# Optimization experiments

Hardware: AMD Instinct MI355X
Metric: run time of the kernel (lower is better)

Reference implementation:

```python
import math
import jax, jax.numpy as jnp
from jax import lax

D_MODEL = 1024
BATCH = 8
SEQ = 8192
DEPTH = 1

GRID_W = 64
CTX_LEN = 256
MIX_WIDTH = D_MODEL
SSM_WIDTH = MIX_WIDTH // 2
SSM_GROUP = 16
SSM_GROUPS = SSM_WIDTH // SSM_GROUP
SSM_STATE = 64
ATTN_WIDTH = MIX_WIDTH - SSM_WIDTH
DIFF_HEADS = 4
DIFF_HEAD_DIM = ATTN_WIDTH // (2 * DIFF_HEADS)
ROT_FREQS = DIFF_HEAD_DIM // 4
ROPE_BASE = 10000.0
IN_WIDTH = SSM_WIDTH + 3 * ATTN_WIDTH
D_FF = 128 * ((8 * D_MODEL // 3 + 127) // 128)
Q_BLOCK = 128
N_MOD = 9
EPS = 1e-6


def rms_norm(x, g):
    xf = x.astype(jnp.float32)
    y = xf * lax.rsqrt(jnp.mean(xf * xf, axis=-1, keepdims=True) + EPS)
    return (y * g.astype(jnp.float32)).astype(x.dtype)


def adaln(h, g, mod, i):
    return rms_norm(h, g) * (1.0 + mod[:, :, 3 * i + 1]) + mod[:, :, 3 * i]


def swiglu(h, w_in, w_out):
    gate, up = jnp.split(h @ w_in, 2, axis=-1)
    return (jax.nn.silu(gate) * up) @ w_out


def axial_rope_tables(rows):
    row = jnp.repeat(jnp.arange(rows, dtype=jnp.float32), GRID_W)
    col = jnp.tile(jnp.arange(GRID_W, dtype=jnp.float32), rows)
    inv_freq = ROPE_BASE ** (-jnp.arange(ROT_FREQS, dtype=jnp.float32) / ROT_FREQS)
    ang = jnp.stack([row[:, None] * inv_freq, col[:, None] * inv_freq], axis=1)
    return jnp.cos(ang), jnp.sin(ang)


def apply_axial_rope(t, cos, sin):
    ts = t.astype(jnp.float32).reshape(*t.shape[:-1], 2, 2, ROT_FREQS)
    x1 = ts[..., 0, :]
    x2 = ts[..., 1, :]
    cb = cos[None, :, None, None]
    sb = sin[None, :, None, None]
    out = jnp.stack([x1 * cb - x2 * sb, x2 * cb + x1 * sb], axis=-2)
    return out.reshape(t.shape).astype(t.dtype)


def cmul(ar, ai, br, bi):
    return ar * br - ai * bi, ar * bi + ai * br


def zoh_discretise(a_re, a_im, log_dt, b_re, b_im):
    dt = jnp.exp(log_dt)[:, None]
    mag = jnp.exp(dt * a_re)
    abar_re = mag * jnp.cos(dt * a_im)
    abar_im = mag * jnp.sin(dt * a_im)
    zr = abar_re - 1.0
    zi = abar_im
    den = a_re * a_re + a_im * a_im
    coef_re = (zr * a_re + zi * a_im) / den
    coef_im = (zi * a_re - zr * a_im) / den
    bbar_re, bbar_im = cmul(coef_re[..., None], coef_im[..., None], b_re, b_im)
    return abar_re, abar_im, bbar_re, bbar_im


def diag_scan(abar_re, abar_im, bu_re, bu_im, reverse):
    length = bu_re.shape[1]
    a_re = jnp.broadcast_to(abar_re, (1, length) + abar_re.shape)
    a_im = jnp.broadcast_to(abar_im, (1, length) + abar_im.shape)

    def combine(e1, e2):
        a1r, a1i, b1r, b1i = e1
        a2r, a2i, b2r, b2i = e2
        ar, ai = cmul(a2r, a2i, a1r, a1i)
        br, bi = cmul(a2r, a2i, b1r, b1i)
        return ar, ai, br + b2r, bi + b2i

    return lax.associative_scan(combine, (a_re, a_im, bu_re, bu_im), axis=1, reverse=reverse)


def s5_readout(h_re, h_im, c_re, c_im):
    return jnp.einsum('blgp,ghp->blgh', h_re, c_re) - jnp.einsum('blgp,ghp->blgh', h_im, c_im)


def s5_bidirectional(u_lat, u_ctx, a_re, a_im, log_dt, b_re, b_im, c_re, c_im, d_skip,
                     w_glu, b_glu, with_ctx_out):
    f32 = jnp.float32
    out_dtype = u_lat.dtype
    u_lat = u_lat.astype(f32)
    u_ctx = u_ctx.astype(f32)
    d_skip = d_skip.astype(f32)
    y_lat = d_skip * u_lat
    y_ctx = d_skip * u_ctx if with_ctx_out else None
    for direction in range(2):
        reverse = direction == 1
        abr, abi, bbr, bbi = zoh_discretise(a_re[direction].astype(f32), a_im[direction].astype(f32),
                                            log_dt[direction].astype(f32),
                                            b_re[direction].astype(f32), b_im[direction].astype(f32))
        cr = c_re[direction].astype(f32)
        ci = c_im[direction].astype(f32)
        buc_r = jnp.einsum('blgh,gph->blgp', u_ctx, bbr)
        buc_i = jnp.einsum('blgh,gph->blgp', u_ctx, bbi)
        _, _, hc_r, hc_i = diag_scan(abr, abi, buc_r, buc_i, reverse)
        end = 0 if reverse else -1
        h0_r = hc_r[:, end][:, None]
        h0_i = hc_i[:, end][:, None]
        bul_r = jnp.einsum('blgh,gph->blgp', u_lat, bbr)
        bul_i = jnp.einsum('blgh,gph->blgp', u_lat, bbi)
        ap_r, ap_i, hl_r, hl_i = diag_scan(abr, abi, bul_r, bul_i, reverse)
        carry_r, carry_i = cmul(ap_r, ap_i, h0_r, h0_i)
        y_lat = y_lat + s5_readout(hl_r + carry_r, hl_i + carry_i, cr, ci)
        if with_ctx_out:
            y_ctx = y_ctx + s5_readout(hc_r, hc_i, cr, ci)

    def glu(y):
        g = jax.nn.gelu(y).reshape(*y.shape[:2], SSM_WIDTH)
        return g * jax.nn.sigmoid(g @ w_glu.astype(f32) + b_glu.astype(f32))

    out_ctx = glu(y_ctx).astype(out_dtype) if with_ctx_out else None
    return glu(y_lat).astype(out_dtype), out_ctx


def diff_softmax_attend(q, k, v, lam):
    s = jnp.einsum('bqhcd,bkhcd->bhcqk', q, k).astype(jnp.float32) * (DIFF_HEAD_DIM ** -0.5)
    p = jax.nn.softmax(s, axis=-1)
    p_diff = p[:, :, 0] - lam * p[:, :, 1]
    return jnp.einsum('bhqk,bkhe->bqhe', p_diff.astype(v.dtype), v)


def differential_attention(q_lat, k_lat, v_lat, q_ctx, k_ctx, v_ctx, lam_q, lam_k, subln_g,
                           lam_init, with_ctx_out):
    f32 = jnp.float32
    lam = (jnp.exp(jnp.sum(lam_q[0].astype(f32) * lam_k[0].astype(f32)))
           - jnp.exp(jnp.sum(lam_q[1].astype(f32) * lam_k[1].astype(f32))) + lam_init)
    B, L = q_lat.shape[:2]
    k_all = jnp.concatenate([k_lat, k_ctx], axis=1)
    v_all = jnp.concatenate([v_lat, v_ctx], axis=1)
    nb = L // Q_BLOCK
    q_blocks = q_lat.reshape(B, nb, Q_BLOCK, DIFF_HEADS, 2, DIFF_HEAD_DIM).swapaxes(0, 1)
    o = lax.map(lambda qb: diff_softmax_attend(qb, k_all, v_all, lam), q_blocks)
    o_lat = o.swapaxes(0, 1).reshape(B, L, DIFF_HEADS, 2 * DIFF_HEAD_DIM)

    def finish(out):
        return (rms_norm(out, subln_g) * (1.0 - lam_init)).reshape(*out.shape[:2], ATTN_WIDTH)

    out_ctx = finish(diff_softmax_attend(q_ctx, k_ctx, v_ctx, lam)) if with_ctx_out else None
    return finish(o_lat), out_ctx


def split_mixer_inputs(p):
    b, n, _ = p.shape
    o1 = SSM_WIDTH
    o2 = o1 + ATTN_WIDTH
    o3 = o2 + ATTN_WIDTH
    u = p[..., :o1].reshape(b, n, SSM_GROUPS, SSM_GROUP)
    q = p[..., o1:o2].reshape(b, n, DIFF_HEADS, 2, DIFF_HEAD_DIM)
    k = p[..., o2:o3].reshape(b, n, DIFF_HEADS, 2, DIFF_HEAD_DIM)
    v = p[..., o3:].reshape(b, n, DIFF_HEADS, 2 * DIFF_HEAD_DIM)
    return u, q, k, v


def hybrid_mixer(h_lat, h_ctx, cos, sin, w_in, w_out, a_re, a_im, log_dt, b_re, b_im, c_re, c_im,
                 d_skip, w_glu, b_glu, lam_q, lam_k, subln_g, lam_init, with_ctx_out):
    u_lat, q_lat, k_lat, v_lat = split_mixer_inputs(h_lat @ w_in)
    u_ctx, q_ctx, k_ctx, v_ctx = split_mixer_inputs(h_ctx @ w_in)
    q_lat = apply_axial_rope(q_lat, cos, sin)
    k_lat = apply_axial_rope(k_lat, cos, sin)
    s_lat, s_ctx = s5_bidirectional(u_lat, u_ctx, a_re, a_im, log_dt, b_re, b_im, c_re, c_im,
                                    d_skip, w_glu, b_glu, with_ctx_out)
    a_lat, a_ctx = differential_attention(q_lat, k_lat, v_lat, q_ctx, k_ctx, v_ctx, lam_q, lam_k,
                                          subln_g, lam_init, with_ctx_out)
    y_lat = jnp.concatenate([s_lat, a_lat], axis=-1) @ w_out
    y_ctx = jnp.concatenate([s_ctx, a_ctx], axis=-1) @ w_out if with_ctx_out else None
    return y_lat, y_ctx


def setup_inputs(seed: int = 0) -> dict:
    key = jax.random.key(seed)
    ks = jax.random.split(key, 26)
    f32 = jnp.float32
    nrm = lambda k, shape, s: jax.random.normal(k, shape, f32) * s
    D, G, P, H = D_MODEL, SSM_GROUPS, SSM_STATE, SSM_GROUP
    a_im0 = math.pi * jnp.arange(P, dtype=f32)
    log_lo, log_hi = math.log(0.001), math.log(0.1)
    return {
        'x': nrm(ks[0], (BATCH, SEQ, D), 1.0),
        'c': nrm(ks[1], (BATCH, D), 1.0),
        'ctx': nrm(ks[2], (BATCH, CTX_LEN, D), 1.0),
        'c_ctx': nrm(ks[3], (D,), 1.0),
        'w_mod': nrm(ks[4], (DEPTH, D, N_MOD * D), 0.5 * D ** -0.5),
        'b_mod': nrm(ks[5], (DEPTH, N_MOD * D), 0.02),
        'norm_g': 1.0 + nrm(ks[6], (DEPTH, 3, D), 0.02),
        'ffn_w_in': nrm(ks[7], (DEPTH, 2, D, 2 * D_FF), D ** -0.5),
        'ffn_w_out': nrm(ks[8], (DEPTH, 2, D_FF, D), D_FF ** -0.5),
        'w_in': nrm(ks[9], (DEPTH, D, IN_WIDTH), D ** -0.5),
        'w_out': nrm(ks[10], (DEPTH, MIX_WIDTH, D), MIX_WIDTH ** -0.5),
        'ssm_a_re': -0.5 + nrm(ks[11], (DEPTH, 2, G, P), 0.01),
        'ssm_a_im': a_im0 + nrm(ks[12], (DEPTH, 2, G, P), 0.01),
        'ssm_log_dt': log_lo + (log_hi - log_lo) * jax.random.uniform(ks[13], (DEPTH, 2, G), f32),
        'ssm_b_re': nrm(ks[14], (DEPTH, 2, G, P, H), (2 * H) ** -0.5),
        'ssm_b_im': nrm(ks[15], (DEPTH, 2, G, P, H), (2 * H) ** -0.5),
        'ssm_c_re': nrm(ks[16], (DEPTH, 2, G, H, P), (2 * P) ** -0.5),
        'ssm_c_im': nrm(ks[17], (DEPTH, 2, G, H, P), (2 * P) ** -0.5),
        'ssm_d': nrm(ks[18], (DEPTH, G, H), 1.0),
        'w_glu': nrm(ks[19], (DEPTH, SSM_WIDTH, SSM_WIDTH), SSM_WIDTH ** -0.5),
        'b_glu': nrm(ks[20], (DEPTH, SSM_WIDTH), 0.02),
        'lam_q': nrm(ks[21], (DEPTH, 2, DIFF_HEAD_DIM), 0.1),
        'lam_k': nrm(ks[22], (DEPTH, 2, DIFF_HEAD_DIM), 0.1),
        'subln_g': 1.0 + nrm(ks[23], (DEPTH, 2 * DIFF_HEAD_DIM), 0.02),
        'final_g': 1.0 + nrm(ks[24], (D,), 0.02),
    }


def reference(x, c, ctx, c_ctx, w_mod, b_mod, norm_g, ffn_w_in, ffn_w_out, w_in, w_out,
              ssm_a_re, ssm_a_im, ssm_log_dt, ssm_b_re, ssm_b_im, ssm_c_re, ssm_c_im, ssm_d,
              w_glu, b_glu, lam_q, lam_k, subln_g, final_g):
    B, L, _ = x.shape
    rows = L // GRID_W
    cos, sin = axial_rope_tables(rows)
    silu_c = jax.nn.silu(c)
    silu_cc = jax.nn.silu(c_ctx)
    for l in range(DEPTH):
        update_ctx = l < DEPTH - 1
        lam_init = 0.8 - 0.6 * math.exp(-0.3 * l)
        mod_lat = (silu_c @ w_mod[l] + b_mod[l]).reshape(B, 1, N_MOD, D_MODEL)
        mod_ctx = (silu_cc @ w_mod[l] + b_mod[l]).reshape(1, 1, N_MOD, D_MODEL)
        x = x + 0.5 * mod_lat[:, :, 2] * swiglu(adaln(x, norm_g[l, 0], mod_lat, 0),
                                                ffn_w_in[l, 0], ffn_w_out[l, 0])
        ctx = ctx + 0.5 * mod_ctx[:, :, 2] * swiglu(adaln(ctx, norm_g[l, 0], mod_ctx, 0),
                                                    ffn_w_in[l, 0], ffn_w_out[l, 0])
        y_lat, y_ctx = hybrid_mixer(adaln(x, norm_g[l, 1], mod_lat, 1),
                                    adaln(ctx, norm_g[l, 1], mod_ctx, 1),
                                    cos, sin, w_in[l], w_out[l], ssm_a_re[l], ssm_a_im[l],
                                    ssm_log_dt[l], ssm_b_re[l], ssm_b_im[l], ssm_c_re[l],
                                    ssm_c_im[l], ssm_d[l], w_glu[l], b_glu[l], lam_q[l], lam_k[l],
                                    subln_g[l], lam_init, update_ctx)
# ... rest of the reference not shown
```

## Files before the change

### kernel.hip

```cpp
#include <hip/hip_runtime.h>
#include <hip/hip_cooperative_groups.h>
#include <cstdio>
#include <cstdint>
namespace cg = cooperative_groups;
namespace pg8 {
#define PG8_LAS __attribute__((address_space(3)))
typedef unsigned short bf16_t;
typedef short bf16x8 __attribute__((ext_vector_type(8)));
typedef float f32x4 __attribute__((ext_vector_type(4)));
typedef unsigned u32x4 __attribute__((ext_vector_type(4)));
constexpr int BM = 256, BK = 64, HALF = 128, HTB = HALF * BK * 2  , STAGE_BYTES = 8 * HTB, NXCD = 8, WGM = 8;

__host__ __device__ __forceinline__ int lds_byte(int r, int c) { const int st = (r >> 4) * 2 + (c >> 5), rr = r & 15, cc = c & 31, ob = rr * 64 + cc * 2; return st * 1024 + (ob ^ (((ob >> 9) & 1) << 5)); }
__host__ __device__ __forceinline__ void stage_rc(int b, int& R, int& C) { const int st = b / 1024, sb = b % 1024, swz = sb ^ (((sb >> 9) & 1) << 5); R = (st >> 1) * 16 + swz / 64; C = (st & 1) * 32 + (swz % 64) / 2; }
__host__ __device__ __forceinline__ int perm32(int rho) { const int n = rho >> 4, i = rho & 15; return 8 * (i >> 2) + 4 * n + (i & 3); }

struct Unit { int pm, pn; };
struct Gemm { const bf16_t* A; const bf16_t* Bt; int M, N, K; };

__device__ __forceinline__ unsigned cvt_pk_bf16(float lo, float hi) { unsigned r; asm volatile("v_cvt_pk_bf16_f32 %0, %1, %2" : "=v"(r) : "v"(lo), "v"(hi)); return r; }
typedef float f32x2 __attribute__((ext_vector_type(2)));
typedef unsigned u32x2 __attribute__((ext_vector_type(2)));
constexpr int ROWS_B = 8448, TILES_B = 33, NROWS = 8 * ROWS_B;

// ... 263 lines not shown
            PG8_WAIT_V(6); PG8_BAR; PG8_MMA(1, 1, At, B1); PG8_BAR;
            }
        }
        if constexpr (ALIGN_EPI) { if (wr == 0) PG8_BAR; }
        if constexpr (!Epi::AFTER_DRAIN) { E(acc, cur, wr, wc, fr, fq); S.done(cur); }
        if (!has_next) break;
#pragma unroll
        for (int a = 0; a < 2; ++a)
#pragma unroll
            for (int b = 0; b < 2; ++b)
#pragma unroll
                for (int m = 0; m < 4; ++m)
#pragma unroll
                    for (int n = 0; n < 2; ++n) acc[a][b][m][n] = (f32x4){0.f, 0.f, 0.f, 0.f};
        cur = nxt; cA = nA; cB = nB; ++ui;
        if constexpr (ALIGN_EPI) { if (wr == 1) PG8_BAR; }
    }
    PG8_WAIT_V(0);
    if constexpr (!ALIGN_EPI) { if (wr == 0) PG8_BAR; }
    PG8_BAR;
    if constexpr (Epi::AFTER_DRAIN) { E.fused(acc, cur, wr, wc, fr, fq, lds, wid, lane); S.done(cur); }
#undef PG8_SA
#undef PG8_SB
#undef PG8_STAGE
#undef PG8_LDA
#undef PG8_LDB
#undef PG8_MMA
#undef PG8_WAIT_V
#undef PG8_WAIT_L
#undef PG8_BAR
#undef PG8_SCHED
}
}

namespace attn {
typedef unsigned short bf16_t;
using bf16x8 = __attribute__((ext_vector_type(8))) short;
using s16x4  = __attribute__((ext_vector_type(4))) short;
using f32x16 = __attribute__((ext_vector_type(16))) float;
using u32x4  = __attribute__((ext_vector_type(4))) unsigned;
constexpr int NW = 8, QBLK = 32, KVBLK = 64;
constexpr float QSCALE = 0.125f * 1.4426950408889634f;
constexpr int LDQ = 512, LDK = 512, LDV = 512, LDO = 512;
constexpr int SHM_V = KVBLK * 128 * 2, SHM_K = KVBLK * 64 * 2, SHM_ATTN = 2 * SHM_V + 2 * SHM_K + NW * 64 * 4;
#define KSWZ64(row, colB) ((row) * 128 + ((colB) ^ ((((row) >> 1) & 7) << 4)))
#define SBAR() __builtin_amdgcn_sched_barrier(0)
__device__ __forceinline__ int crow(int r, int hi) { return (r & 3) + 8 * (r >> 2) + 4 * hi; }
__device__ __forceinline__ unsigned cvtpk(float lo, float hi) { unsigned r; asm volatile("v_cvt_pk_bf16_f32 %0, %1, %2" : "=v"(r) : "v"(lo), "v"(hi)); return r; }
constexpr float THR2 = 11.5f;
template <bool FIRST, bool GUARD>
__device__ __forceinline__ void partialSM(f32x16& p0, f32x16& p1, float& m_reg, float& alpha) {
  if (!GUARD) {
    alpha = 1.f;
#pragma unroll
    for (int r = 0; r < 16; ++r) p0[r] = __builtin_amdgcn_exp2f(p0[r]);
    return;
  }
  if (!FIRST) { if (__builtin_expect(__any(m_reg != 0.f), 0)) {
#pragma unroll
      for (int r = 0; r < 16; ++r) { p0[r] -= m_reg; p1[r] -= m_reg; } } }
  float a = fmaxf(fmaxf(p0[0], p0[1]), p1[0]), b = fmaxf(fmaxf(p0[2], p0[3]), p1[1]); a = fmaxf(fmaxf(a, p1[2]), p1[3]);
#pragma unroll
  for (int r = 4; r < 16; r += 4) { a = fmaxf(fmaxf(a, p0[r]), p0[r + 1]); b = fmaxf(fmaxf(b, p0[r + 2]), p0[r + 3]); a = fmaxf(fmaxf(a, p1[r]), p1[r + 1]); b = fmaxf(fmaxf(b, p1[r + 2]), p1[r + 3]); }
  float pmax = fmaxf(a, b);
  { auto rr = __builtin_amdgcn_permlane32_swap(__float_as_uint(pmax), __float_as_uint(pmax), false, false);
    pmax = fmaxf(__uint_as_float(rr[0]), __uint_as_float(rr[1])); }
  alpha = 1.f;
  if (FIRST) {
    if (__builtin_expect(__any(fabsf(pmax) > THR2), 0)) { const float dl = fabsf(pmax) > THR2 ? pmax : 0.f; m_reg = dl;
#pragma unroll
      for (int r = 0; r < 16; ++r) { p0[r] -= dl; p1[r] -= dl; } }
  } else {
    if (__builtin_expect(__any(pmax > THR2), 0)) { const float dl = fmaxf(pmax, 0.f); m_reg += dl;
#pragma unroll
      for (int r = 0; r < 16; ++r) { p0[r] -= dl; p1[r] -= dl; }
      alpha = __builtin_amdgcn_exp2f(-dl); }
  }
#pragma unroll
  for (int r = 0; r < 16; ++r) p0[r] = __builtin_amdgcn_exp2f(p0[r]);
}
__device__ __forceinline__ void finishSM(f32x16& p0, f32x16& p1, bf16x8& pa0, bf16x8& pa1, bf16x8& pa2, bf16x8& pa3) {
#pragma unroll
  for (int r = 0; r < 16; ++r) p1[r] = __builtin_amdgcn_exp2f(p1[r]);
#define PK4(P, BASE, OUT) do { unsigned a0 = cvtpk(P[BASE + 0], P[BASE + 1]), a1 = cvtpk(P[BASE + 2], P[BASE + 3]);   \
    unsigned b0 = cvtpk(P[BASE + 4], P[BASE + 5]), b1 = cvtpk(P[BASE + 6], P[BASE + 7]);                              \
    auto r0 = __builtin_amdgcn_permlane32_swap(a0, b0, false, false); auto r1 = __builtin_amdgcn_permlane32_swap(a1, b1, false, false); \
    u32x4 w = {r0[0], r1[0], r0[1], r1[1]}; OUT = *reinterpret_cast<bf16x8*>(&w); } while (0)
  PK4(p0, 0, pa0); PK4(p0, 8, pa1); PK4(p1, 0, pa2); PK4(p1, 8, pa3);
#undef PK4
}
__device__ __forceinline__ void qkt(f32x16& p0, f32x16& p1, const char* Ks, const bf16x8* qr, int r32, int hi) {
  p0 = f32x16{}; p1 = f32x16{};
#pragma unroll
  for (int d0 = 0; d0 < 4; ++d0) { const int cb = (d0 * 16 + hi * 8) * 2;
    bf16x8 b0 = *reinterpret_cast<const bf16x8*>(Ks + KSWZ64(r32, cb));
    bf16x8 b1 = *reinterpret_cast<const bf16x8*>(Ks + KSWZ64(32 + r32, cb));
    p0 = __builtin_amdgcn_mfma_f32_32x32x16_bf16(b0, qr[d0], p0, 0, 0, 0);
    p1 = __builtin_amdgcn_mfma_f32_32x32x16_bf16(b1, qr[d0], p1, 0, 0, 0); }
}
__device__ __forceinline__ int v_st(int k, int c) { const int kk = (k & ~0xC) | ((k & 4) << 1) | ((k & 8) >> 1); return ((kk >> 3) * 4 + (c >> 5)) * 512 + ((kk & 7) * 32 + (c & 31)) * 2; }
__device__ __forceinline__ int v_rd_base(int lane) { return ((lane & 3) << 3) | (((lane >> 2) & 3) << 6) | (((lane >> 4) & 1) << 5) | (((lane >> 5) & 1) << 8); }
constexpr int v_rd_off(int d0, int ks, int half) { return d0 * 512 + ks * 4096 + half * 2048; }
template <int OFF> __device__ __forceinline__ s16x4 tr_read(int vb) {
  s16x4 r; asm volatile("ds_read_b64_tr_b16 %0, %1 offset:%2" : "=&v"(r) : "v"(vb), "i"(OFF) : "memory"); return r;
}
template <int D0> __device__ __forceinline__ void pv_one(f32x16& od, int vb, bf16x8 pa0, bf16x8 pa1, bf16x8 pa2, bf16x8 pa3) {
  const s16x4 l0 = tr_read<v_rd_off(D0, 0, 0)>(vb), h0 = tr_read<v_rd_off(D0, 0, 1)>(vb), l1 = tr_read<v_rd_off(D0, 1, 0)>(vb), h1 = tr_read<v_rd_off(D0, 1, 1)>(vb);
  const s16x4 l2 = tr_read<v_rd_off(D0, 2, 0)>(vb), h2 = tr_read<v_rd_off(D0, 2, 1)>(vb), l3 = tr_read<v_rd_off(D0, 3, 0)>(vb), h3 = tr_read<v_rd_off(D0, 3, 1)>(vb);
  asm volatile("s_waitcnt lgkmcnt(0)" ::: "memory"); SBAR();
#define PK(L, H) (bf16x8){L[0], L[1], L[2], L[3], H[0], H[1], H[2], H[3]}
  od = __builtin_amdgcn_mfma_f32_32x32x16_bf16(pa0, PK(l0, h0), od, 0, 0, 0);
  od = __builtin_amdgcn_mfma_f32_32x32x16_bf16(pa1, PK(l1, h1), od, 0, 0, 0);
  od = __builtin_amdgcn_mfma_f32_32x32x16_bf16(pa2, PK(l2, h2), od, 0, 0, 0);
  od = __builtin_amdgcn_mfma_f32_32x32x16_bf16(pa3, PK(l3, h3), od, 0, 0, 0);
#undef PK
}
__device__ __forceinline__ void pv_d0(f32x16* o, f32x16& osum, int vb, bf16x8 pa0, bf16x8 pa1, bf16x8 pa2, bf16x8 pa3) {
  { const bf16x8 ones = {16256, 16256, 16256, 16256, 16256, 16256, 16256, 16256};
    osum = __builtin_amdgcn_mfma_f32_32x32x16_bf16(pa0, ones, osum, 0, 0, 0); osum = __builtin_amdgcn_mfma_f32_32x32x16_bf16(pa1, ones, osum, 0, 0, 0);
    osum = __builtin_amdgcn_mfma_f32_32x32x16_bf16(pa2, ones, osum, 0, 0, 0); osum = __builtin_amdgcn_mfma_f32_32x32x16_bf16(pa3, ones, osum, 0, 0, 0); }
  pv_one<0>(o[0], vb, pa0, pa1, pa2, pa3); pv_one<1>(o[1], vb, pa0, pa1, pa2, pa3); pv_one<2>(o[2], vb, pa0, pa1, pa2, pa3); pv_one<3>(o[3], vb, pa0, pa1, pa2, pa3);
}
template <int COMP, bool GUARD>
__device__ __forceinline__ bool body(const bf16_t* __restrict__ Qb, const bf16_t* __restrict__ Kh, const bf16_t* __restrict__ Vh, float* Ob, bf16_t* __restrict__ SAo, float lam, const float* __restrict__ sg, int seq, char* lds) {
  int tid_ = threadIdx.x; asm volatile("" : "+v"(tid_));
  const int tid = tid_, wid = tid >> 6, lane = tid & 63, r32 = lane & 31, hi = lane >> 5;
  char* V_lds = lds; char* K_lds = lds + 4 * SHM_V;
  float* ws = (float*)(lds + 4 * SHM_V + 4 * SHM_K) + wid * 64; float* al_l = ws + 32;
  float m_reg = 0.f; f32x16 o[4] = {}; f32x16 osum = {}; bf16x8 qr[4];
  const bf16_t* Qw = Qb + (long)(wid * QBLK + r32) * LDQ + hi * 8;
#pragma unroll
  for (int d0 = 0; d0 < 4; ++d0) qr[d0] = *reinterpret_cast<const bf16x8*>(Qw + d0 * 16);
  const int sr = tid >> 4, sc = (tid & 15) * 8, vst0 = v_st(sr, sc), vst1 = v_st(32 + sr, sc);
  const int ksr = tid >> 3, ksc = (tid & 7) * 8, kst = KSWZ64(ksr, ksc * 2);
  const int vb0 = (int)(uintptr_t)V_lds + v_rd_base(lane);
  bf16x8 rvs0, rvs1, rks0;
#define SLOAD(k0) do { rvs0 = *reinterpret_cast<const bf16x8*>(&Vh[(long)((k0) + sr) * LDV + sc]); rvs1 = *reinterpret_cast<const bf16x8*>(&Vh[(long)((k0) + 32 + sr) * LDV + sc]); \
    rks0 = *reinterpret_cast<const bf16x8*>(&Kh[(long)((k0) + ksr) * LDK + ksc]); } while (0)
#define SWRITE(slot) do { *(bf16x8*)(V_lds + (slot) * SHM_V + vst0) = rvs0; *(bf16x8*)(V_lds + (slot) * SHM_V + vst1) = rvs1; *(bf16x8*)(K_lds + (slot) * SHM_K + kst) = rks0; } while (0)
#define RESC(a) do { if (__any((a) < 1.f)) { if (hi == 0) al_l[r32] = (a); asm volatile("s_waitcnt lgkmcnt(0)" ::: "memory"); \
    _Pragma("unroll") for (int r = 0; r < 16; ++r) { const float f_ = al_l[crow(r, hi)]; osum[r] *= f_; _Pragma("unroll") for (int d = 0; d < 4; ++d) o[d][r] *= f_; } } } while (0)
  f32x16 pA0, pA1, pB0, pB1; float alA, alB; bf16x8 pa0, pa1, pa2, pa3; const int NT = seq / KVBLK;
  SLOAD(0); SWRITE(0); SLOAD(KVBLK); __syncthreads();
  qkt(pA0, pA1, K_lds, qr, r32, hi); partialSM<true, GUARD>(pA0, pA1, m_reg, alA);
  SWRITE(1); SLOAD(2 * KVBLK); __syncthreads();
  const int grp = __builtin_amdgcn_readfirstlane(wid >> 2);
#define ITER(X0, X1, Y0, Y1, alX, i) do { const int scur = (i) & 3, sp = ((i) - 1) & 3, sn = ((i) + 1) & 3; \
    SBAR(); qkt(X0, X1, K_lds + scur * SHM_K, qr, r32, hi); \
    finishSM(Y0, Y1, pa0, pa1, pa2, pa3); SBAR(); \
    if (grp) { SWRITE(sn); if ((i) + 2 < NT) SLOAD(((i) + 2) * KVBLK); __syncthreads(); } \
    pv_d0(o, osum, vb0 + sp * SHM_V, pa0, pa1, pa2, pa3); partialSM<false, GUARD>(X0, X1, m_reg, alX); \
    if (GUARD) RESC(alX); \
    if (!grp) { SWRITE(sn); if ((i) + 2 < NT) SLOAD(((i) + 2) * KVBLK); __syncthreads(); } } while (0)
  int i = 1;
  for (; i + 1 < NT; i += 2) {
    ITER(pB0, pB1, pA0, pA1, alB, i);
    ITER(pA0, pA1, pB0, pB1, alA, i + 1);
  }
  { const int scur = i & 3, sp = (i - 1) & 3;
  SBAR(); qkt(pB0, pB1, K_lds + scur * SHM_K, qr, r32, hi);
  finishSM(pA0, pA1, pa0, pa1, pa2, pa3); SBAR();
  pv_d0(o, osum, vb0 + sp * SHM_V, pa0, pa1, pa2, pa3); partialSM<false, GUARD>(pB0, pB1, m_reg, alB);
  if (GUARD) RESC(alB);
  finishSM(pB0, pB1, pa0, pa1, pa2, pa3); SBAR();
  pv_d0(o, osum, vb0 + scur * SHM_V, pa0, pa1, pa2, pa3); }
#undef ITER
  if (!GUARD) {
    bool ok = true;
#pragma unroll
    for (int r = 0; r < 16; ++r) ok = ok && (osum[r] > 0.f) && (osum[r] < 3.0e38f);
    if (__syncthreads_or(ok ? 0 : 1)) return true;
  }
  float rli[16];
#pragma unroll
  for (int r = 0; r < 16; ++r) rli[r] = __builtin_amdgcn_rcpf(osum[r]);
  float* Ow = Ob + (long)(wid * QBLK) * LDO;
  if (COMP == 0) {
#pragma unroll
    for (int r = 0; r < 16; ++r) { const int orow = crow(r, hi);
#pragma unroll
      for (int d0 = 0; d0 < 4; ++d0) Ow[(long)orow * LDO + d0 * 32 + r32] = o[d0][r] * rli[r]; }
  } else {
    float ss[16];
#pragma unroll
    for (int r = 0; r < 16; ++r) { const int orow = crow(r, hi); float q = 0.f;
#pragma unroll
      for (int d0 = 0; d0 < 4; ++d0) { const float d = Ow[(long)orow * LDO + d0 * 32 + r32] - lam * (o[d0][r] * rli[r]); o[d0][r] = d; q = fmaf(d, d, q); }
      ss[r] = q; }
#pragma unroll
    for (int r = 0; r < 16; ++r) { float q = ss[r]; q += __shfl_xor(q, 1); q += __shfl_xor(q, 2); q += __shfl_xor(q, 4); q += __shfl_xor(q, 8); q += __shfl_xor(q, 16);
      ss[r] = 1.0f / sqrtf(q * (1.0f / 128.0f) + 1e-6f); }
    float gsub[4];
#pragma unroll
    for (int d0 = 0; d0 < 4; ++d0) gsub[d0] = sg[d0 * 32 + r32] * 0.8f;
    bf16_t* Sw = SAo + (long)(wid * QBLK) * 1024;
#pragma unroll
    for (int r = 0; r < 16; ++r) { const int orow = crow(r, hi);
#pragma unroll
      for (int d0 = 0; d0 < 4; ++d0) { const float y = o[d0][r] * ss[r] * gsub[d0]; unsigned u = __builtin_bit_cast(unsigned, y); u = (u + 0x7fffu + ((u >> 16) & 1u)) >> 16;
        Sw[(long)orow * 1024 + d0 * 32 + r32] = (bf16_t)u; } }
  }
  asm volatile("s_waitcnt vmcnt(0) lgkmcnt(0)" ::: "memory"); __syncthreads();
  return false;
#undef SLOAD
#undef SWRITE
#undef RESC
}
#undef SBAR
}

#define GAS __attribute__((address_space(1)))
#define LAS __attribute__((address_space(3)))
typedef unsigned short bf16;
typedef unsigned v4u __attribute__((ext_vector_type(4)));
typedef float f32x4 __attribute__((ext_vector_type(4)));
typedef float f32x16 __attribute__((ext_vector_type(16)));
typedef short bf16x8 __attribute__((ext_vector_type(8)));

constexpr int NWAVES = 8, NTHR = 512;
constexpr int DM = 1024, DFF = 2816, NB = 8, SEQ = 8192, CTXL = 256, NMODV = 9 * DM;
constexpr int ROWS_B = 8448, TILES_B = 33, NROWS = NB * ROWS_B;

constexpr size_t MiB = 1u << 20;
constexpr size_t WS_CTL = 0, CTL_ZERO_BYTES = 1 * MiB;
constexpr size_t WS_MOD = 4096;
constexpr size_t WS_BIAS1 = 352 * 1024, WS_BIAS2 = 640 * 1024;
constexpr size_t WS_RSS1 = 69 * MiB, WS_RSS2 = 69 * MiB + 512 * 1024;
constexpr size_t WS_BAR = 512 * 1024, BAR_ZERO_BYTES = 16384;
constexpr size_t WS_ABAR = 1 * MiB, WS_APOW = WS_ABAR + 32768, WS_BBT = WS_APOW + 32768, WS_CM = WS_BBT + 262144, WS_ROPE = WS_CM + 262144;
constexpr size_t WS_W1A = 2 * MiB, WS_W1B = 13 * MiB, WS_W2A = 19 * MiB, WS_W2B = 30 * MiB, WS_WIN = 36 * MiB, WS_WOUT = 40 * MiB, WS_WGLU = 42 * MiB;
constexpr size_t WS_E = 43 * MiB, WS_HIN = 52 * MiB, WS_XC = 61 * MiB;
constexpr size_t WS_XN = 70 * MiB;
constexpr size_t WS_ACT = 202 * MiB;
constexpr size_t WS_OATT = WS_ACT, WS_G = WS_ACT + 264 * MiB;
// ... 336 lines not shown
#define ssm_a_re KIN(11)
#define ssm_a_im KIN(12)
#define ssm_log_dt KIN(13)
#define ssm_b_re KIN(14)
#define ssm_b_im KIN(15)
#define ssm_c_re KIN(16)
#define ssm_c_im KIN(17)
#define ssm_d KIN(18)
#define w_glu KIN(19)
#define b_glu KIN(20)
#define lam_q KIN(21)
#define lam_k KIN(22)
#define subln_g KIN(23)
#define final_g KIN(24)
#define MISC ((float*)(ws_p + WS_CTL))
#define MOD ((float*)(ws_p + WS_MOD))
#define ABAR ((float2*)(ws_p + WS_ABAR))
#define APOW ((float2*)(ws_p + WS_APOW))
#define BBT ((bf16*)(ws_p + WS_BBT))
#define CM ((bf16*)(ws_p + WS_CM))
#define ROPE ((float*)(ws_p + WS_ROPE))
#define W1A ((bf16*)(ws_p + WS_W1A))
#define W1B ((bf16*)(ws_p + WS_W1B))
#define W2A ((bf16*)(ws_p + WS_W2A))
#define W2B ((bf16*)(ws_p + WS_W2B))
#define WIN ((bf16*)(ws_p + WS_WIN))
#define WOUT ((bf16*)(ws_p + WS_WOUT))
#define WGLU ((bf16*)(ws_p + WS_WGLU))
#define EST ((float2*)(ws_p + WS_E))
#define HIN ((float2*)(ws_p + WS_HIN))
#define XC ((float*)(ws_p + WS_XC))
#define XN ((bf16*)(ws_p + WS_XN))
#define SA ((bf16*)(ws_p + WS_XN))
#define ACT ((bf16*)(ws_p + WS_ACT))
#define OATT ((float*)(ws_p + WS_OATT))
#define GB ((bf16*)(ws_p + WS_G))
#define YFB ((float*)(ws_p + WS_OATT + 132 * MiB))
#define BIAS1 ((float*)(ws_p + WS_BIAS1))
#define BIAS2 ((float*)(ws_p + WS_BIAS2))
#define RSS1 ((float*)(ws_p + WS_RSS1))
#define RSS2 ((float*)(ws_p + WS_RSS2))
#define XN2 ((bf16*)(ws_p + WS_U))
#define UB ((bf16*)(ws_p + WS_U))
#define QB ((bf16*)(ws_p + WS_Q))
#define KB ((bf16*)(ws_p + WS_K))
#define VB ((bf16*)(ws_p + WS_V))
    (void)a;
    { volatile LAS unsigned* st0 = (volatile LAS unsigned*)(ldsl + 138240); if (tid < 4) st0[tid] = 0u; }
    __syncthreads();
    XcdBarrier xbar = xcd_barrier_post((unsigned*)(ws_p + WS_BAR), (volatile LAS unsigned*)(ldsl + 138240));
#define GSYNC() xcd_barrier(xbar)

    PH(0) {
        if (bx < 288) {
            LAS float* sl = (LAS float*)ldsl; LAS float* part = (LAS float*)(ldsl + 36864);
            for (int i = tid; i < 9 * DM; i += NTHR) { const float v = i < 8 * DM ? cvec[i] : c_ctx[i - 8 * DM]; sl[i] = v / (1.0f + __expf(-v)); }
            __syncthreads();
            for (int unit = bx; unit < 288; unit += G) {
                const int cl = tid & 31, kg = tid >> 5, k0 = kg * 64; const float* wp = w_mod + (size_t)k0 * NMODV + unit * 32 + cl;
                float acc[9];
#pragma unroll
                for (int i = 0; i < 9; ++i) acc[i] = 0.f;
                float wv[64];
#pragma unroll
                for (int kk = 0; kk < 64; ++kk) wv[kk] = wp[(size_t)kk * NMODV];
#pragma unroll
                for (int kk = 0; kk < 64; kk += 4) {
#pragma unroll
                    for (int i = 0; i < 9; ++i) { const f32x4 sv = *(const LAS f32x4*)(sl + i * DM + k0 + kk); acc[i] = fmaf(sv.x, wv[kk], fmaf(sv.y, wv[kk + 1], fmaf(sv.z, wv[kk + 2], fmaf(sv.w, wv[kk + 3], acc[i])))); }
                }
#pragma unroll
                for (int i = 0; i < 9; ++i) part[(kg * 9 + i) * 32 + cl] = acc[i];
                __syncthreads();
                if (tid < 288) { const int i = tid >> 5; float sum = 0.f;
#pragma unroll
                    for (int k = 0; k < 16; ++k) sum += part[(k * 9 + i) * 32 + cl];
                    MOD[i * NMODV + unit * 32 + cl] = sum + b_mod[unit * 32 + cl]; }
                __syncthreads();
            }
        }
        __syncthreads();
        {
            LAS float* scr = (LAS float*)(ldsl + wave * 16384);
            constexpr int I_1A = (DM / 64) * (2 * DFF / 32), I_1B = (DFF / 64) * (DM / 32), I_IN = (DM / 64) * (2048 / 32);
            constexpr int NITEMS = I_1A + I_1B + I_IN;
            for (int it = gw; it < NITEMS; it += NGW) {
                int r = it;
                if (r < I_1A) { transpose_item(ffn_w_in, DM, 2 * DFF, W1A, 1, scr, r, lane); continue; } r -= I_1A;
                if (r < I_1B) { transpose_item(ffn_w_out, DFF, DM, W1B, 0, scr, r, lane); continue; } r -= I_1B;
                transpose_item(w_in, DM, 2048, WIN, 2, scr, r, lane);
            }
        }
        const int gt = bx * NTHR + tid, NT_ALL = G * NTHR;
        for (int i = gt; i < 2 * 32 * 64; i += NT_ALL) {
            const int p = i & 63, dg = i >> 6;
            const double dt = dexp((double)ssm_log_dt[dg]), are = (double)ssm_a_re[i], aim = (double)ssm_a_im[i];
            double s1, c1, s2, c2; dsincos(dt * aim, s1, c1); dsincos(256.0 * dt * aim, s2, c2);
            const double mag = dexp(dt * are), mag2 = dexp(256.0 * dt * are);
            const double abr = mag * c1, abi = mag * s1;
            ABAR[i] = make_float2((float)abr, (float)abi); APOW[i] = make_float2((float)(mag2 * c2), (float)(mag2 * s2));
            const double zr = abr - 1.0, zi = abi, den = are * are + aim * aim;
            const double cr = (zr * are + zi * aim) / den, ci = (zi * are - zr * aim) / den;
            const float* bre = ssm_b_re + (size_t)i * 16; const float* bim = ssm_b_im + (size_t)i * 16;
            bf16* dre = BBT + ((size_t)(dg * 4 + (p >> 5)) * 32 + (p & 31)) * 16; bf16* dim = BBT + ((size_t)(dg * 4 + 2 + (p >> 5)) * 32 + (p & 31)) * 16;
#pragma unroll
            for (int h = 0; h < 16; ++h) { const double br = (double)bre[h], bi = (double)bim[h]; dre[h] = (bf16)f2bf((float)(cr * br - ci * bi)); dim[h] = (bf16)f2bf((float)(cr * bi + ci * br)); }
        }
        for (int i = gt; i < 2 * 32 * 16 * 64; i += NT_ALL) {
            const int p = i & 63, dgh = i >> 6;
            ((unsigned*)CM)[(size_t)dgh * 64 + p] = pk2(ssm_c_re[i], -ssm_c_im[i]);
        }
        for (int i = gt; i < 128 * 16; i += NT_ALL) {
            const int f = i & 15, pos = i >> 4;
            const double inv = dexp(-(double)f * (9.210340371976182736 / 16.0)); double s, c; dsincos((double)pos * inv, s, c);
            ROPE[2 * i] = (float)c; ROPE[2 * i + 1] = (float)s;
        }
        for (int i = gt; i < NROWS; i += NT_ALL) { RSS1[i] = 0.f; RSS2[i] = 0.f; }
        if (gt == 0) { float s0 = 0.f, s1 = 0.f; for (int d = 0; d < 64; ++d) { s0 += lam_q[d] * lam_k[d]; s1 += lam_q[64 + d] * lam_k[64 + d]; } MISC[0] = expf(s0) - expf(s1) + 0.2f; }
    }
    grid.sync();

#define NORM_PASS(SRC_LAT, SRC_CTX, NIDX, LATONLY) do { int tid_l = threadIdx.x; asm volatile("" : "+v"(tid_l)); const int lane_l = tid_l & 63, gw_l = vcu * NWAVES + __builtin_amdgcn_readfirstlane(tid_l >> 6); \
        for (int it = gw_l; it < NROWS / 16; it += NGW) { const int r0 = it * 16, pm = r0 >> 8, b = pm / TILES_B, jt = pm - b * TILES_B, rl = r0 & 255; \
            if ((LATONLY) && jt == 32) continue; \
            const float* src = jt < 32 ? (SRC_LAT) + ((size_t)b * SEQ + jt * 256 + rl) * DM : (SRC_CTX) + ((size_t)b * CTXL + rl) * DM; \
            const float* mv = MOD + (jt < 32 ? b : 8) * NMODV + 3 * (NIDX) * DM; \
            norm_rows16<0>(src, XN + (size_t)r0 * DM, nullptr, norm_g + (NIDX) * DM, mv, mv + DM, lane_l); } } while (0)

    PH(1) {
        if (bx < 240) {
            const bool isin = bx < 64; const int unit = isin ? bx : bx - 64, N = isin ? 2048 : 2 * DFF, soff = isin ? 3 * DM : 6 * DM;
            const float* W = isin ? w_in : ffn_w_in + (size_t)DM * 2 * DFF; float* BO = isin ? BIAS1 : BIAS2;
            LAS float* sl = (LAS float*)ldsl; LAS float* part = (LAS float*)(ldsl + 36864);
            for (int i = tid; i < 9 * DM; i += NTHR) sl[i] = MOD[(i >> 10) * NMODV + soff + (i & 1023)];
            __syncthreads();
            const int cl = tid & 31, kg = tid >> 5, k0 = kg * 64; const float* wp = W + (size_t)k0 * N + unit * 32 + cl;
            float acc[9];
#pragma unroll
            for (int i = 0; i < 9; ++i) acc[i] = 0.f;
            float wv[64];
#pragma unroll
            for (int kk = 0; kk < 64; ++kk) wv[kk] = wp[(size_t)kk * N];
#pragma unroll
            for (int kk = 0; kk < 64; kk += 4) {
#pragma unroll
                for (int i = 0; i < 9; ++i) { const f32x4 sv = *(const LAS f32x4*)(sl + i * DM + k0 + kk); acc[i] = fmaf(sv.x, wv[kk], fmaf(sv.y, wv[kk + 1], fmaf(sv.z, wv[kk + 2], fmaf(sv.w, wv[kk + 3], acc[i])))); }
            }
#pragma unroll
            for (int i = 0; i < 9; ++i) part[(kg * 9 + i) * 32 + cl] = acc[i];
            __syncthreads();
            if (tid < 288) { const int i = tid >> 5; float sum = 0.f;
#pragma unroll
                for (int k = 0; k < 16; ++k) sum += part[(k * 9 + i) * 32 + cl];
                const int src = unit * 32 + cl; int drow = src;
                if (isin) { if (src >= 512 && src < 1536) drow = unit * 32 + 2 * (cl & 15) + (cl >> 4); }
                else { const int up = src >= DFF ? 1 : 0, ff = src - up * DFF; drow = (ff >> 7) * 256 + up * 128 + (ff & 127); }
                BO[i * N + drow] = sum; }
            __syncthreads();
        }
        NORM_PASS(x_in, ctx, 0, false);
    }
    GSYNC();
    PH(2) { pg8::Gemm g{XN, W1A, NROWS, 2 * DFF, DM}; pg8::TileOrder S; S.init(264, 22, G, bx, 0); pg8::EpiSwiglu E{ACT, DFF, nullptr, nullptr};
      pg8::gemm_phase<pg8::EpiSwiglu, pg8::TileOrder, true, true>(ldsl, g, S, E); }
    GSYNC();
    PH(3) { pg8::Gemm g{ACT, W1B, NROWS, DM, DFF}; pg8::TileOrder S; S.init(264, 4, G, bx, 0); pg8::EpiResidNorm E{x_in, ctx, out_p, XC, MOD, 2 * DM, 1, norm_g + DM, 4 * DM, XN, RSS1};
      pg8::gemm_phase<pg8::EpiResidNorm, pg8::TileOrder, true, true>(ldsl, g, S, E);
      if (bx >= 32) {
          int tid_l = threadIdx.x; asm volatile("" : "+v"(tid_l)); const int lane_l = tid_l & 63, wave_l = __builtin_amdgcn_readfirstlane(tid_l >> 6);
          LAS float* scr = (LAS float*)(ldsl + wave_l * 16384);
          constexpr int I_1A = (DM / 64) * (2 * DFF / 32), I_1B = (DFF / 64) * (DM / 32), I_OUT = (DM / 64) * (DM / 32), I_GLU = (512 / 64) * (512 / 32);
          for (int it = (bx - 32) * NWAVES + wave_l; it < I_1A + I_1B + I_OUT + I_GLU; it += (G - 32) * NWAVES) {
              int r = it;
              if (r < I_1A) { transpose_item(ffn_w_in + (size_t)DM * 2 * DFF, DM, 2 * DFF, W2A, 1, scr, r, lane_l); continue; } r -= I_1A;
              if (r < I_1B) { transpose_item(ffn_w_out + (size_t)DFF * DM, DFF, DM, W2B, 0, scr, r, lane_l); continue; } r -= I_1B;
              if (r < I_OUT) { transpose_item(w_out, DM, DM, WOUT, 0, scr, r, lane_l); continue; } r -= I_OUT;
              transpose_item(w_glu, 512, 512, WGLU, 0, scr, r, lane_l);
          }
      } }
    GSYNC();
    PH(5) { pg8::Gemm g{XN, WIN, NROWS, 2048, DM}; pg8::TileOrder S; S.init(264, 8, G, bx, 0); pg8::EpiInproj E{UB, QB, KB, VB, ROPE, RSS1, BIAS1};
      pg8::gemm_phase<pg8::EpiInproj, pg8::TileOrder, true, true>(ldsl, g, S, E); }
    GSYNC();
    PH(6) for (int un = vcu; un < 8 * 33 * 4; un += G) { const int gq = un & 3, bc = un >> 2, b = bc / 33, c = bc - b * 33;
        s5_unit_a(ldsl, b, c, gq, UB, ABAR, BBT, EST); }
    GSYNC();
    PH(7) if (bx < 64) {
        int tid_c = threadIdx.x; asm volatile("" : "+v"(tid_c));
        const int i = bx * NTHR + tid_c;
        const int p = i & 63, dir = (i >> 6) & 1, g = (i >> 7) & 31, b = i >> 12;
        const float2 ap = APOW[(dir * 32 + g) * 64 + p];
#define SIDX(cc) (((((size_t)b * 33 + (cc)) * 32 + g) * 2 + dir) * 64 + p)
        float2 h = EST[SIDX(32)];
        if (dir == 0) { HIN[SIDX(0)] = h; for (int c = 0; c < 31; ++c) { const float2 e = EST[SIDX(c)]; const float nr = fmaf(ap.x, h.x, fmaf(-ap.y, h.y, e.x)), ni = fmaf(ap.x, h.y, fmaf(ap.y, h.x, e.y)); h = make_float2(nr, ni); HIN[SIDX(c + 1)] = h; } }
        else { HIN[SIDX(31)] = h; for (int c = 31; c > 0; --c) { const float2 e = EST[SIDX(c)]; const float nr = fmaf(ap.x, h.x, fmaf(-ap.y, h.y, e.x)), ni = fmaf(ap.x, h.y, fmaf(ap.y, h.x, e.y)); h = make_float2(nr, ni); HIN[SIDX(c - 1)] = h; } }
#undef SIDX
    }
    PH(8) {
        const float lam = MISC[0];
        unsigned redo_mask = 0u;
        {
        int k_ = 0;
        for (int un = vcu; un < 8 * 4 * 32; un += G, ++k_) {
            const int qb = un & 31, bh = un >> 5, b = bh >> 2, h = bh & 3;
            const size_t rb = (size_t)b * ROWS_B, rq = rb + (size_t)qb * 256;
            const attn::bf16_t* q0 = QB + rq * 512 + h * 128; const attn::bf16_t* k0 = KB + rb * 512 + h * 128; const attn::bf16_t* v0 = VB + rb * 512 + h * 128;
            float* st = OATT + rq * 512 + h * 128; attn::bf16_t* so = SA + rq * 1024 + 512 + h * 128;
            bool redo = attn::body<0, false>(q0, k0, v0, st, nullptr, lam, subln_g, ROWS_B, (char*)lds);
            if (!redo) redo = attn::body<1, false>(q0 + 64, k0 + 64, v0, st, so, lam, subln_g, ROWS_B, (char*)lds);
            if (redo) redo_mask |= 1u << k_;
        }
        }
        if (redo_mask) {
            int k_ = 0;
            for (int un = vcu; un < 8 * 4 * 32; un += G, ++k_) {
                if (!((redo_mask >> k_) & 1u)) continue;
                const int qb = un & 31, bh = un >> 5, b = bh >> 2, h = bh & 3;
                const size_t rb = (size_t)b * ROWS_B, rq = rb + (size_t)qb * 256;
                const attn::bf16_t* q0 = QB + rq * 512 + h * 128; const attn::bf16_t* k0 = KB + rb * 512 + h * 128; const attn::bf16_t* v0 = VB + rb * 512 + h * 128;
                float* st = OATT + rq * 512 + h * 128; attn::bf16_t* so = SA + rq * 1024 + 512 + h * 128;
                (void)attn::body<0, true>(q0, k0, v0, st, nullptr, lam, subln_g, ROWS_B, (char*)lds);
                (void)attn::body<1, true>(q0 + 64, k0 + 64, v0, st, so, lam, subln_g, ROWS_B, (char*)lds);
            }
        }
    }
    GSYNC();
    PH(9) for (int un = vcu; un < 8 * 32 * 4; un += G) { const int gq = un & 3, bc = un >> 2, b = bc >> 5, c = bc & 31;
        s5_unit<true>(ldsl, b, c, gq, UB, ABAR, BBT, CM, HIN, EST, ssm_d, GB, YFB); }
    GSYNC();
    PH(10) { pg8::Gemm g{GB, WGLU, NROWS, 512, 512}; pg8::TileOrder S; S.init(256, 2, G, bx, 1); pg8::EpiGlu E{GB, b_glu, SA};
      pg8::gemm_phase<pg8::EpiGlu, pg8::TileOrder, true, true>(ldsl, g, S, E); }
    GSYNC();
    PH(12) { pg8::Gemm g{SA, WOUT, NROWS, DM, DM}; pg8::TileOrder S; S.init(256, 4, G, bx, 1); pg8::EpiResidNorm E{out_p, XC, out_p, XC, MOD, 5 * DM, 0, norm_g + 2 * DM, 7 * DM, XN2, RSS2};
      pg8::gemm_phase<pg8::EpiResidNorm, pg8::TileOrder, true, true>(ldsl, g, S, E); }
    GSYNC();
    PH(14) { pg8::Gemm g{XN2, W2A, NROWS, 2 * DFF, DM}; pg8::TileOrder S; S.init(256, 22, G, bx, 1); pg8::EpiSwiglu E{ACT, DFF, RSS2, BIAS2};
      pg8::gemm_phase<pg8::EpiSwiglu, pg8::TileOrder, true, true>(ldsl, g, S, E); }
    GSYNC();
    PH(15) { pg8::Gemm g{ACT, W2B, NROWS, DM, DFF}; pg8::TileOrder S; S.init(256, 4, G, bx, 1); pg8::EpiResid E{out_p, XC, out_p, XC, MOD, 8 * DM, 0.5f};
      pg8::gemm_phase<pg8::EpiResid, pg8::TileOrder, true, true>(ldsl, g, S, E); }
    GSYNC();
    PH(16) { int tid_l = threadIdx.x; asm volatile("" : "+v"(tid_l)); const int lane_l = tid_l & 63, gw_l = vcu * NWAVES + __builtin_amdgcn_readfirstlane(tid_l >> 6);
        for (int it = gw_l; it < NB * SEQ / 16; it += NGW) norm_rows16<1>(out_p + (size_t)it * 16 * DM, nullptr, out_p + (size_t)it * 16 * DM, final_g, nullptr, nullptr, lane_l); }
#undef NORM_PASS
}

extern "C" void kernel_launch(void* const* d_in, const int* in_sizes, int n_in, void* d_out, int out_size, void* d_ws, size_t ws_size, hipStream_t stream) {
    static int grid = 0;
    if (grid == 0) {
        if (n_in != 25 || in_sizes[0] != NB * SEQ * DM || out_size != NB * SEQ * DM || ws_size < WS_END) {
            fprintf(stderr, "kernel_launch: shape mismatch (n_in %d, in0 %d, out %d, ws %zu, need %zu); nothing launched\n", n_in, n_in > 0 ? in_sizes[0] : -1, out_size, ws_size, (size_t)WS_END); grid = -1; return; }
        int dev = 0, cus = 0, per_cu = 0;
        if (hipGetDevice(&dev) != hipSuccess || hipDeviceGetAttribute(&cus, hipDeviceAttributeMultiprocessorCount, dev) != hipSuccess) { grid = -1; return; }
        if (hipFuncSetAttribute((const void*)hymba_fwd, hipFuncAttributeMaxDynamicSharedMemorySize, LDS_BYTES) != hipSuccess) { fprintf(stderr, "kernel_launch: hipFuncSetAttribute failed\n"); grid = -1; return; }
        if (hipOccupancyMaxActiveBlocksPerMultiprocessor(&per_cu, (const void*)hymba_fwd, NTHR, LDS_BYTES) != hipSuccess || per_cu < 1) { fprintf(stderr, "kernel_launch: occupancy query says %d\n", per_cu); per_cu = 1; }
        (void)hipGetLastError();
// ... 13 lines not shown
```

Measured before the change: 5.515 ms.

## Software-pipeline PV LDS reads and defer weight transposes into later GEMM phases

The attention P·V step gets a double-buffered variant for the non-guarded path: the transposed LDS reads for the next head-dim slice are issued while the MFMAs for the current slice run. The V LDS store swizzle and the P packing drop the permlane32 swap, so the fragment layouts change together. The weight transposes for the second FFN output and the input projection move out of the prologue and into the tail of the phase-2 and phase-3 GEMMs, run by blocks that would otherwise sit idle. This shortens the serial prologue before the first GEMM and hides LDS latency, at the cost of more registers and a layout change that must stay consistent between the V store and the read path.

```diff
diff --git a/kernel.hip b/kernel.hip
--- a/kernel.hip
+++ b/kernel.hip
@@ -369,10 +369,8 @@
 __device__ __forceinline__ void finishSM(f32x16& p0, f32x16& p1, bf16x8& pa0, bf16x8& pa1, bf16x8& pa2, bf16x8& pa3) {
 #pragma unroll
   for (int r = 0; r < 16; ++r) p1[r] = __builtin_amdgcn_exp2f(p1[r]);
-#define PK4(P, BASE, OUT) do { unsigned a0 = cvtpk(P[BASE + 0], P[BASE + 1]), a1 = cvtpk(P[BASE + 2], P[BASE + 3]);   \
-    unsigned b0 = cvtpk(P[BASE + 4], P[BASE + 5]), b1 = cvtpk(P[BASE + 6], P[BASE + 7]);                              \
-    auto r0 = __builtin_amdgcn_permlane32_swap(a0, b0, false, false); auto r1 = __builtin_amdgcn_permlane32_swap(a1, b1, false, false); \
-    u32x4 w = {r0[0], r1[0], r0[1], r1[1]}; OUT = *reinterpret_cast<bf16x8*>(&w); } while (0)
+#define PK4(P, BASE, OUT) do { u32x4 w = {cvtpk(P[BASE + 0], P[BASE + 1]), cvtpk(P[BASE + 2], P[BASE + 3]), cvtpk(P[BASE + 4], P[BASE + 5]), cvtpk(P[BASE + 6], P[BASE + 7])}; \
+    OUT = *reinterpret_cast<bf16x8*>(&w); } while (0)
   PK4(p0, 0, pa0); PK4(p0, 8, pa1); PK4(p1, 0, pa2); PK4(p1, 8, pa3);
 #undef PK4
 }
@@ -385,7 +383,7 @@
     p0 = __builtin_amdgcn_mfma_f32_32x32x16_bf16(b0, qr[d0], p0, 0, 0, 0);
     p1 = __builtin_amdgcn_mfma_f32_32x32x16_bf16(b1, qr[d0], p1, 0, 0, 0); }
 }
-__device__ __forceinline__ int v_st(int k, int c) { const int kk = (k & ~0xC) | ((k & 4) << 1) | ((k & 8) >> 1); return ((kk >> 3) * 4 + (c >> 5)) * 512 + ((kk & 7) * 32 + (c & 31)) * 2; }
+__device__ __forceinline__ int v_st(int k, int c) { const int kk = k; return ((kk >> 3) * 4 + (c >> 5)) * 512 + ((kk & 7) * 32 + (c & 31)) * 2; }
 __device__ __forceinline__ int v_rd_base(int lane) { return ((lane & 3) << 3) | (((lane >> 2) & 3) << 6) | (((lane >> 4) & 1) << 5) | (((lane >> 5) & 1) << 8); }
 constexpr int v_rd_off(int d0, int ks, int half) { return d0 * 512 + ks * 4096 + half * 2048; }
 template <int OFF> __device__ __forceinline__ s16x4 tr_read(int vb) {
@@ -408,6 +406,27 @@
     osum = __builtin_amdgcn_mfma_f32_32x32x16_bf16(pa2, ones, osum, 0, 0, 0); osum = __builtin_amdgcn_mfma_f32_32x32x16_bf16(pa3, ones, osum, 0, 0, 0); }
   pv_one<0>(o[0], vb, pa0, pa1, pa2, pa3); pv_one<1>(o[1], vb, pa0, pa1, pa2, pa3); pv_one<2>(o[2], vb, pa0, pa1, pa2, pa3); pv_one<3>(o[3], vb, pa0, pa1, pa2, pa3);
 }
+#define TRSET(L, D0) do { L[0] = tr_read<v_rd_off(D0, 0, 0)>(vb); L[1] = tr_read<v_rd_off(D0, 0, 1)>(vb); L[2] = tr_read<v_rd_off(D0, 1, 0)>(vb); L[3] = tr_read<v_rd_off(D0, 1, 1)>(vb); \
+    L[4] = tr_read<v_rd_off(D0, 2, 0)>(vb); L[5] = tr_read<v_rd_off(D0, 2, 1)>(vb); L[6] = tr_read<v_rd_off(D0, 3, 0)>(vb); L[7] = tr_read<v_rd_off(D0, 3, 1)>(vb); } while (0)
+#define PKV(L, k) (bf16x8){L[2 * (k)][0], L[2 * (k)][1], L[2 * (k)][2], L[2 * (k)][3], L[2 * (k) + 1][0], L[2 * (k) + 1][1], L[2 * (k) + 1][2], L[2 * (k) + 1][3]}
+#define MM4(OD, L) do { OD = __builtin_amdgcn_mfma_f32_32x32x16_bf16(pa0, PKV(L, 0), OD, 0, 0, 0); OD = __builtin_amdgcn_mfma_f32_32x32x16_bf16(pa1, PKV(L, 1), OD, 0, 0, 0); \
+    OD = __builtin_amdgcn_mfma_f32_32x32x16_bf16(pa2, PKV(L, 2), OD, 0, 0, 0); OD = __builtin_amdgcn_mfma_f32_32x32x16_bf16(pa3, PKV(L, 3), OD, 0, 0, 0); } while (0)
+#define LWAIT() do { asm volatile("s_waitcnt lgkmcnt(0)" ::: "memory"); SBAR(); } while (0)
+__device__ __forceinline__ void pv_d0_pipe(f32x16* o, f32x16& osum, int vb, bf16x8 pa0, bf16x8 pa1, bf16x8 pa2, bf16x8 pa3) {
+  s16x4 LA[8], LB[8];
+  TRSET(LA, 0); SBAR();
+  { const bf16x8 ones = {16256, 16256, 16256, 16256, 16256, 16256, 16256, 16256};
+    osum = __builtin_amdgcn_mfma_f32_32x32x16_bf16(pa0, ones, osum, 0, 0, 0); osum = __builtin_amdgcn_mfma_f32_32x32x16_bf16(pa1, ones, osum, 0, 0, 0);
+    osum = __builtin_amdgcn_mfma_f32_32x32x16_bf16(pa2, ones, osum, 0, 0, 0); osum = __builtin_amdgcn_mfma_f32_32x32x16_bf16(pa3, ones, osum, 0, 0, 0); }
+  LWAIT(); TRSET(LB, 1); SBAR(); MM4(o[0], LA); SBAR();
+  LWAIT(); TRSET(LA, 2); SBAR(); MM4(o[1], LB); SBAR();
+  LWAIT(); TRSET(LB, 3); SBAR(); MM4(o[2], LA); SBAR();
+  LWAIT(); MM4(o[3], LB);
+}
+#undef TRSET
+#undef PKV
+#undef MM4
+#undef LWAIT
 template <int COMP, bool GUARD>
 __device__ __forceinline__ bool body(const bf16_t* __restrict__ Qb, const bf16_t* __restrict__ Kh, const bf16_t* __restrict__ Vh, float* Ob, bf16_t* __restrict__ SAo, float lam, const float* __restrict__ sg, int seq, char* lds) {
   int tid_ = threadIdx.x; asm volatile("" : "+v"(tid_));
@@ -436,7 +455,7 @@
     SBAR(); qkt(X0, X1, K_lds + scur * SHM_K, qr, r32, hi); \
     finishSM(Y0, Y1, pa0, pa1, pa2, pa3); SBAR(); \
     if (grp) { SWRITE(sn); if ((i) + 2 < NT) SLOAD(((i) + 2) * KVBLK); __syncthreads(); } \
-    pv_d0(o, osum, vb0 + sp * SHM_V, pa0, pa1, pa2, pa3); partialSM<false, GUARD>(X0, X1, m_reg, alX); \
+    if (GUARD) pv_d0(o, osum, vb0 + sp * SHM_V, pa0, pa1, pa2, pa3); else pv_d0_pipe(o, osum, vb0 + sp * SHM_V, pa0, pa1, pa2, pa3); partialSM<false, GUARD>(X0, X1, m_reg, alX); \
     if (GUARD) RESC(alX); \
     if (!grp) { SWRITE(sn); if ((i) + 2 < NT) SLOAD(((i) + 2) * KVBLK); __syncthreads(); } } while (0)
   int i = 1;
@@ -939,14 +958,8 @@
         __syncthreads();
         {
             LAS float* scr = (LAS float*)(ldsl + wave * 16384);
-            constexpr int I_1A = (DM / 64) * (2 * DFF / 32), I_1B = (DFF / 64) * (DM / 32), I_IN = (DM / 64) * (2048 / 32);
-            constexpr int NITEMS = I_1A + I_1B + I_IN;
-            for (int it = gw; it < NITEMS; it += NGW) {
-                int r = it;
-                if (r < I_1A) { transpose_item(ffn_w_in, DM, 2 * DFF, W1A, 1, scr, r, lane); continue; } r -= I_1A;
-                if (r < I_1B) { transpose_item(ffn_w_out, DFF, DM, W1B, 0, scr, r, lane); continue; } r -= I_1B;
-                transpose_item(w_in, DM, 2048, WIN, 2, scr, r, lane);
-            }
+            constexpr int I_1A = (DM / 64) * (2 * DFF / 32);
+            for (int it = gw; it < I_1A; it += NGW) transpose_item(ffn_w_in, DM, 2 * DFF, W1A, 1, scr, it, lane);
         }
         const int gt = bx * NTHR + tid, NT_ALL = G * NTHR;
         for (int i = gt; i < 2 * 32 * 64; i += NT_ALL) {
@@ -1019,16 +1032,23 @@
     }
     GSYNC();
     PH(2) { pg8::Gemm g{XN, W1A, NROWS, 2 * DFF, DM}; pg8::TileOrder S; S.init(264, 22, G, bx, 0); pg8::EpiSwiglu E{ACT, DFF, nullptr, nullptr};
-      pg8::gemm_phase<pg8::EpiSwiglu, pg8::TileOrder, true, true>(ldsl, g, S, E); }
+      pg8::gemm_phase<pg8::EpiSwiglu, pg8::TileOrder, true, true>(ldsl, g, S, E);
+      if (bx >= 176) {
+          int tid_l = threadIdx.x; asm volatile("" : "+v"(tid_l)); const int lane_l = tid_l & 63, wave_l = __builtin_amdgcn_readfirstlane(tid_l >> 6);
+          LAS float* scr = (LAS float*)(ldsl + wave_l * 16384);
+          constexpr int I_1B = (DFF / 64) * (DM / 32);
+          for (int it = (bx - 176) * NWAVES + wave_l; it < I_1B; it += (G - 176) * NWAVES) transpose_item(ffn_w_out, DFF, DM, W1B, 0, scr, it, lane_l);
+      } }
     GSYNC();
     PH(3) { pg8::Gemm g{ACT, W1B, NROWS, DM, DFF}; pg8::TileOrder S; S.init(264, 4, G, bx, 0); pg8::EpiResidNorm E{x_in, ctx, out_p, XC, MOD, 2 * DM, 1, norm_g + DM, 4 * DM, XN, RSS1};
       pg8::gemm_phase<pg8::EpiResidNorm, pg8::TileOrder, true, true>(ldsl, g, S, E);
       if (bx >= 32) {
           int tid_l = threadIdx.x; asm volatile("" : "+v"(tid_l)); const int lane_l = tid_l & 63, wave_l = __builtin_amdgcn_readfirstlane(tid_l >> 6);
           LAS float* scr = (LAS float*)(ldsl + wave_l * 16384);
-          constexpr int I_1A = (DM / 64) * (2 * DFF / 32), I_1B = (DFF / 64) * (DM / 32), I_OUT = (DM / 64) * (DM / 32), I_GLU = (512 / 64) * (512 / 32);
-          for (int it = (bx - 32) * NWAVES + wave_l; it < I_1A + I_1B + I_OUT + I_GLU; it += (G - 32) * NWAVES) {
+          constexpr int I_1A = (DM / 64) * (2 * DFF / 32), I_1B = (DFF / 64) * (DM / 32), I_OUT = (DM / 64) * (DM / 32), I_GLU = (512 / 64) * (512 / 32), I_IN = (DM / 64) * (2048 / 32);
+          for (int it = (bx - 32) * NWAVES + wave_l; it < I_IN + I_1A + I_1B + I_OUT + I_GLU; it += (G - 32) * NWAVES) {
               int r = it;
+              if (r < I_IN) { transpose_item(w_in, DM, 2048, WIN, 2, scr, r, lane_l); continue; } r -= I_IN;
               if (r < I_1A) { transpose_item(ffn_w_in + (size_t)DM * 2 * DFF, DM, 2 * DFF, W2A, 1, scr, r, lane_l); continue; } r -= I_1A;
               if (r < I_1B) { transpose_item(ffn_w_out + (size_t)DFF * DM, DFF, DM, W2B, 0, scr, r, lane_l); continue; } r -= I_1B;
               if (r < I_OUT) { transpose_item(w_out, DM, DM, WOUT, 0, scr, r, lane_l); continue; } r -= I_OUT;
```

Measured after the change: 5.492 ms. About the same (-0.4%).
